# Kernel tuning notes

Measured on AMD Instinct MI355X. Metric: run time of the kernel, lower is better.

The kernel has to match this reference:

```python
"""Hybrid interleaved decoder trunk: Mamba-2 SSD layers alternate with stick-breaking attention layers.

Layer i uses token mixer (i mod 2): even layers = Mamba-2 SSD (grouped B/C, causal depthwise conv on x/B/C,
SiLU output gate, chunked scan), odd layers = stick-breaking attention (sigmoid breaks, log-space cumulative
sums, strictly causal, no positional encoding). Every layer is followed by a gated ConvFFN (causal depthwise
conv width 3 between up-projection and activation). Pre-RMSNorm on every sub-layer, plain residual adds,
final RMSNorm.

Input  x: (BATCH, SEQ, D_MODEL) float32
Output  : (BATCH, SEQ, D_MODEL)
"""
import jax, jax.numpy as jnp
from jax import lax
import numpy as np

D_MODEL = 1024
BATCH = 8
SEQ = 4096
DEPTH = 4

N_MIXERS = 2
N_SSD_LAYERS = (DEPTH + 1) // 2
N_SB_LAYERS = DEPTH // 2
NORM_EPS = 1e-6

SSD_EXPAND = 2
SSD_D_INNER = SSD_EXPAND * D_MODEL
SSD_HEAD_DIM = 64
SSD_HEADS = SSD_D_INNER // SSD_HEAD_DIM
SSD_GROUPS = 8
SSD_HEADS_PER_GROUP = SSD_HEADS // SSD_GROUPS
SSD_STATE = 128
SSD_CONV = 4
SSD_CHUNK = 128
SSD_CONV_DIM = SSD_D_INNER + 2 * SSD_GROUPS * SSD_STATE
SSD_IN_DIM = SSD_D_INNER + SSD_CONV_DIM + SSD_HEADS
SSD_DT_MIN = 1e-3
SSD_DT_MAX = 1e-1

SB_HEADS = 16
SB_HEAD_DIM = D_MODEL // SB_HEADS
SB_Q_BLOCK = 128

FFN_D_FF = 2816
FFN_CONV = 3


def rms_norm(x, g):
    xf = x.astype(jnp.float32)
    y = xf * lax.rsqrt(jnp.mean(xf * xf, axis=-1, keepdims=True) + NORM_EPS)
    return (y * g.astype(jnp.float32)).astype(x.dtype)


def causal_dwconv(u, w, b):
    width = w.shape[0]
    s = u.shape[1]
    up = jnp.pad(u, ((0, 0), (width - 1, 0), (0, 0)))
    return b + sum(w[k] * up[:, k:k + s] for k in range(width))


def ssd_chunked_scan(xdt, a, bm, cm):
    """xdt (B,S,H,P) dt-scaled inputs; a (B,S,H) float32 log-decay A*dt; bm, cm (B,S,G,N).
    Returns y (B,S,H,P) float32 with h_t = exp(a_t) h_{t-1} + B_t xdt_t^T, y_t = C_t h_t."""
    bsz, s = xdt.shape[:2]
    L, G, HG, P, N = SSD_CHUNK, SSD_GROUPS, SSD_HEADS_PER_GROUP, SSD_HEAD_DIM, SSD_STATE
    nc = s // L

    def to_chunks(t):
        t = t.reshape((bsz, nc, L) + t.shape[2:])
        return jnp.moveaxis(t, 1, 0)

    xc = to_chunks(xdt.reshape(bsz, s, G, HG, P))
    ac = to_chunks(a.reshape(bsz, s, G, HG))
    bc = to_chunks(bm)
    cc = to_chunks(cm)
    causal = jnp.tril(jnp.ones((L, L), dtype=bool))[None, :, :, None, None]

    def step(state, inp):
        x_c, a_c, b_c, c_c = inp
        acum = jnp.cumsum(a_c, axis=1)
        seg = acum[:, :, None] - acum[:, None, :]
        decay = jnp.exp(jnp.where(causal, seg, -jnp.inf))
        cb = jnp.einsum('btgn,bsgn->btsg', c_c, b_c)
        scores = cb[..., None] * decay
        y_diag = jnp.einsum('btsgh,bsghp->btghp', scores, x_c)
        y_off = jnp.einsum('btgn,bghpn->btghp', c_c, state) * jnp.exp(acum)[..., None]
        last = acum[:, -1]
        w_s = jnp.exp(last[:, None] - acum)
        new_state = (state * jnp.exp(last)[..., None, None]
                     + jnp.einsum('bsgn,bsghp->bghpn', b_c, x_c * w_s[..., None]))
        return new_state, (y_diag + y_off).astype(jnp.float32)

    state0 = jnp.zeros((bsz, G, HG, P, N), jnp.float32)
    _, ys = lax.scan(step, state0, (xc, ac, bc, cc))
    return jnp.moveaxis(ys, 0, 1).reshape(bsz, s, SSD_HEADS, P)


def ssd_mixer(h, w_in, conv_w, conv_b, dt_bias, a_log, d_skip, norm_g, w_out):
    bsz, s, _ = h.shape
    proj = h @ w_in
    z, xbc, dt = jnp.split(proj, [SSD_D_INNER, SSD_D_INNER + SSD_CONV_DIM], axis=-1)
    xbc = jax.nn.silu(causal_dwconv(xbc, conv_w, conv_b))
    xs, bm, cm = jnp.split(xbc, [SSD_D_INNER, SSD_D_INNER + SSD_GROUPS * SSD_STATE], axis=-1)
    xs = xs.reshape(bsz, s, SSD_HEADS, SSD_HEAD_DIM)
    bm = bm.reshape(bsz, s, SSD_GROUPS, SSD_STATE)
    cm = cm.reshape(bsz, s, SSD_GROUPS, SSD_STATE)
    dt = jax.nn.softplus(dt.astype(jnp.float32) + dt_bias.astype(jnp.float32))
    a = -jnp.exp(a_log.astype(jnp.float32)) * dt
    y = ssd_chunked_scan(xs * dt[..., None], a, bm, cm)
    y = y + d_skip[:, None] * xs
    y = y.reshape(bsz, s, SSD_D_INNER).astype(h.dtype)
    y = rms_norm(y * jax.nn.silu(z), norm_g)
    return y @ w_out


def stick_breaking_mixer(h, w_qkv, w_out):
    bsz, s, _ = h.shape
    qkv = (h @ w_qkv).reshape(bsz, s, 3, SB_HEADS, SB_HEAD_DIM)
    q = jnp.moveaxis(qkv[:, :, 0], 1, 2)
    k = jnp.moveaxis(qkv[:, :, 1], 1, 2)
    v = jnp.moveaxis(qkv[:, :, 2], 1, 2)
    scale = SB_HEAD_DIM ** -0.5
    outs = []
    for blk in range(s // SB_Q_BLOCK):
        q0 = blk * SB_Q_BLOCK
        kv_end = q0 + SB_Q_BLOCK
        logits = jnp.einsum('bhqd,bhkd->bhqk', q[:, :, q0:kv_end], k[:, :, :kv_end]).astype(jnp.float32) * scale
        qpos = q0 + jnp.arange(SB_Q_BLOCK)[:, None]
        kpos = jnp.arange(kv_end)[None, :]
        strict = kpos < qpos
        log_beta = jax.nn.log_sigmoid(logits)
        log_fail = jnp.where(strict, jax.nn.log_sigmoid(-logits), 0.0)
        suffix = lax.cumsum(log_fail, axis=3, reverse=True) - log_fail
        weights = jnp.where(strict, jnp.exp(log_beta + suffix), 0.0)
        outs.append(jnp.einsum('bhqk,bhkd->bhqd', weights.astype(v.dtype), v[:, :, :kv_end]))
    o = jnp.concatenate(outs, axis=2)
    o = jnp.moveaxis(o, 1, 2).reshape(bsz, s, D_MODEL)
    return o @ w_out


def conv_ffn(h, w_in, conv_w, conv_b, w_out):
    u = causal_dwconv(h @ w_in, conv_w, conv_b)
    gate, up = jnp.split(u, 2, axis=-1)
    return (jax.nn.silu(gate) * up) @ w_out


def setup_inputs(seed: int = 0) -> dict:
    key = jax.random.key(seed)
    ks = jax.random.split(key, 24)
    f32 = jnp.float32
    out_scale = (2.0 * DEPTH) ** -0.5

    def nrm(k, shape, scale):
        return jax.random.normal(k, shape, f32) * scale

    x = jax.random.normal(ks[0], (BATCH, SEQ, D_MODEL), f32)
    mix_norm = 1.0 + nrm(ks[1], (DEPTH, D_MODEL), 0.02)
    ffn_norm = 1.0 + nrm(ks[2], (DEPTH, D_MODEL), 0.02)
    final_norm = 1.0 + nrm(ks[3], (D_MODEL,), 0.02)

    ssd_w_in = nrm(ks[4], (N_SSD_LAYERS, D_MODEL, SSD_IN_DIM), D_MODEL ** -0.5)
    ssd_conv_w = nrm(ks[5], (N_SSD_LAYERS, SSD_CONV, SSD_CONV_DIM), SSD_CONV ** -0.5)
    ssd_conv_b = nrm(ks[6], (N_SSD_LAYERS, SSD_CONV_DIM), 0.02)
    u = jax.random.uniform(ks[7], (N_SSD_LAYERS, SSD_HEADS), f32)
    dt0 = jnp.exp(u * (np.log(SSD_DT_MAX) - np.log(SSD_DT_MIN)) + np.log(SSD_DT_MIN))
    ssd_dt_bias = dt0 + jnp.log(-jnp.expm1(-dt0))
    ssd_a_log = jnp.log(jax.random.uniform(ks[8], (N_SSD_LAYERS, SSD_HEADS), f32, 1.0, 16.0))
    ssd_d = 1.0 + nrm(ks[9], (N_SSD_LAYERS, SSD_HEADS), 0.1)
    ssd_norm = 1.0 + nrm(ks[10], (N_SSD_LAYERS, SSD_D_INNER), 0.02)
    ssd_w_out = nrm(ks[11], (N_SSD_LAYERS, SSD_D_INNER, D_MODEL), SSD_D_INNER ** -0.5 * out_scale)

    sb_w_qkv = nrm(ks[12], (N_SB_LAYERS, D_MODEL, 3 * D_MODEL), D_MODEL ** -0.5)
    sb_w_out = nrm(ks[13], (N_SB_LAYERS, D_MODEL, D_MODEL), D_MODEL ** -0.5 * out_scale)

    ffn_w_in = nrm(ks[14], (DEPTH, D_MODEL, 2 * FFN_D_FF), D_MODEL ** -0.5)
    ffn_conv_w = nrm(ks[15], (DEPTH, FFN_CONV, 2 * FFN_D_FF), FFN_CONV ** -0.5)
    ffn_conv_b = nrm(ks[16], (DEPTH, 2 * FFN_D_FF), 0.02)
    ffn_w_out = nrm(ks[17], (DEPTH, FFN_D_FF, D_MODEL), FFN_D_FF ** -0.5 * out_scale)

    return {"x": x, "mix_norm": mix_norm, "ffn_norm": ffn_norm, "final_norm": final_norm,
            "ssd_w_in": ssd_w_in, "ssd_conv_w": ssd_conv_w, "ssd_conv_b": ssd_conv_b,
            "ssd_dt_bias": ssd_dt_bias, "ssd_a_log": ssd_a_log, "ssd_d": ssd_d,
            "ssd_norm": ssd_norm, "ssd_w_out": ssd_w_out,
            "sb_w_qkv": sb_w_qkv, "sb_w_out": sb_w_out,
            "ffn_w_in": ffn_w_in, "ffn_conv_w": ffn_conv_w, "ffn_conv_b": ffn_conv_b,
            "ffn_w_out": ffn_w_out}


def reference(x, mix_norm, ffn_norm, final_norm,
              ssd_w_in, ssd_conv_w, ssd_conv_b, ssd_dt_bias, ssd_a_log, ssd_d, ssd_norm, ssd_w_out,
              sb_w_qkv, sb_w_out,
              ffn_w_in, ffn_conv_w, ffn_conv_b, ffn_w_out):
    for i in range(DEPTH):
        h = rms_norm(x, mix_norm[i])
        j = i // N_MIXERS
        if i % N_MIXERS == 0:
            x = x + ssd_mixer(h, ssd_w_in[j], ssd_conv_w[j], ssd_conv_b[j], ssd_dt_bias[j],
                              ssd_a_log[j], ssd_d[j], ssd_norm[j], ssd_w_out[j])
        else:
            x = x + stick_breaking_mixer(h, sb_w_qkv[j], sb_w_out[j])
        x = x + conv_ffn(rms_norm(x, ffn_norm[i]), ffn_w_in[i], ffn_conv_w[i], ffn_conv_b[i], ffn_w_out[i])
    return rms_norm(x, final_norm)
```

## Files before the change

### kernel.hip

```cpp
#include <hip/hip_runtime.h>
#include <hip/hip_cooperative_groups.h>
#include <cstdio>
#include <cstdint>
namespace cg = cooperative_groups;

#define LAS __attribute__((address_space(3)))
typedef unsigned short bf16_t;
typedef short bf16x8 __attribute__((ext_vector_type(8)));
typedef float f32x4 __attribute__((ext_vector_type(4)));
typedef float f32x16 __attribute__((ext_vector_type(16)));
typedef unsigned u32x4 __attribute__((ext_vector_type(4)));
typedef unsigned u32x2 __attribute__((ext_vector_type(2)));
typedef float f32x2_t __attribute__((ext_vector_type(2)));
typedef __bf16 bf16x2_t __attribute__((ext_vector_type(2)));

constexpr int T = 32768, SEQ = 4096, DM = 1024;
constexpr int SSD_DI = 2048, SSD_CONVD = 4096, SSD_IN = 6176, SSD_H = 32;
constexpr int FF = 2816;
constexpr float EPS = 1e-6f;
constexpr int NTHREADS = 512;

constexpr size_t MiB = 1u << 20;
constexpr size_t WS_BAR = 0;
constexpr size_t WS_SS0 = 128 * 1024;
// ... 293 lines not shown
#pragma unroll
            for (int n = 0; n < 2; ++n)
#pragma unroll
              for (int j = 0; j < 4; ++j) { const int c = colt + bj * HALF + 4 * n + j;
                Vt[((size_t)(b * 1024 + c)) * SEQ + s] = f2bf(acc[ai][bj][m][n][j]); } }
    }
  }
};

template <int HALO> struct ConvCarry {
  LAS float* carry;
  __device__ __forceinline__ void publish(const f32x4 (&acc)[2][2][4][2], int wr, int wc, int fr, int fq) const {
    if (fr >= 16 - HALO) {
#pragma unroll
      for (int ai = 0; ai < 2; ++ai)
#pragma unroll
        for (int bj = 0; bj < 2; ++bj)
#pragma unroll
          for (int n = 0; n < 2; ++n) *(LAS f32x4*)(carry + ((2 * ai + wr) * HALO + (fr - (16 - HALO))) * 256 + 128 * bj + 32 * wc + 8 * fq + 4 * n) = acc[ai][bj][3][n];
    }
    asm volatile("s_waitcnt lgkmcnt(0)" ::: "memory"); __builtin_amdgcn_s_barrier(); asm volatile("" ::: "memory");
  }
  template <int D> __device__ __forceinline__ f32x4 prev(const f32x4 (&acc)[2][2][4][2], int ai, int bj, int m, int n, int wr, int wc, int fr, int fq) const {
    f32x4 b;
    if (m == 0) { int B = 2 * ai + wr - 1; const bool none = B < 0; B = none ? 0 : B; int ri = HALO + fr - D; ri = ri > HALO - 1 ? HALO - 1 : ri;
      b = *(const LAS f32x4*)(carry + (B * HALO + ri) * 256 + 128 * bj + 32 * wc + 8 * fq + 4 * n);
      if (none) b = (f32x4){0.f, 0.f, 0.f, 0.f}; }
    else b = rot16x4<D>(acc[ai][bj][m - 1][n]);
    f32x4 r;
#pragma unroll
    for (int j = 0; j < 4; ++j) r[j] = __int_as_float(__builtin_amdgcn_update_dpp(__float_as_int(b[j]), __float_as_int(acc[ai][bj][m][n][j]), 0x110 + D, 0xf, 0xf, false));
    return r;
  }
};

struct EpiFfnIn {
  static constexpr bool PERM = true;
  bf16_t* O; const float* cw; const float* cb; ConvCarry<2> cc; const float* ssin; LAS float* rtab; LAS float* wtab; float* PB; float* UB;
  __device__ __forceinline__ void prefetch(const Unit& u, int lane, int w4) const {
    __builtin_amdgcn_global_load_lds((const unsigned*)(ssin + u.pm * 256 + 64 * w4 + lane), (LAS unsigned*)(rtab + 64 * w4), 4, 0, 0);
#pragma unroll
    for (int q = 0; q < 4; ++q) { const int ck = w4 + 4 * q, e = 64 * ck + lane, v = e >> 7, c = 128 * u.pn + (e & 127);
      const float* src = (v & 3) == 3 ? cb + (v >> 2) * FF + c : cw + ((v & 3) * 2 + (v >> 2)) * FF + c; __builtin_amdgcn_global_load_lds((const unsigned*)(src), (LAS unsigned*)(wtab + 64 * ck), 4, 0, 0); } }
  __device__ __forceinline__ void operator()(f32x4 (&acc)[2][2][4][2], const Unit& u, int wr, int wc, int fr_, int fq_) const {
    int fr = fr_, fq = fq_; asm volatile("" : "+v"(fr), "+v"(fq));
#pragma unroll
    for (int ai = 0; ai < 2; ++ai)
#pragma unroll
      for (int m = 0; m < 4; ++m) { const float rs = rsqrtf(ss_f(rtab[128 * ai + 64 * wr + 16 * m + fr]) * (1.f / DM) + EPS);
#pragma unroll
        for (int bj = 0; bj < 2; ++bj) { acc[ai][bj][m][0] *= rs; acc[ai][bj][m][1] *= rs; } }
    cc.publish(acc, wr, wc, fr, fq);
    const bool seq_start = ((u.pm * 256) & (SEQ - 1)) == 0;
    const int ch0 = 128 * u.pn + 32 * wc + 8 * fq;
    if (wr == 1 && fr >= 14) {
#pragma unroll
      for (int n = 0; n < 2; ++n) { float* ub = UB + ((size_t)u.pm * 2 + (fr - 14)) * (2 * FF) + ch0 + 4 * n; *(f32x4*)ub = acc[1][0][3][n]; *(f32x4*)(ub + FF) = acc[1][1][3][n]; } }
#pragma unroll
    for (int n = 0; n < 2; ++n) {
      const int ch = ch0 + 4 * n; const LAS float* wp = wtab + 32 * wc + 8 * fq + 4 * n;
      const f32x4 g0 = *(const LAS f32x4*)(wp), g1 = *(const LAS f32x4*)(wp + 128), g2 = *(const LAS f32x4*)(wp + 256), gb = *(const LAS f32x4*)(wp + 384);
      const f32x4 u0 = *(const LAS f32x4*)(wp + 512), u1 = *(const LAS f32x4*)(wp + 640), u2 = *(const LAS f32x4*)(wp + 768), ub = *(const LAS f32x4*)(wp + 896);
#pragma unroll
      for (int ai = 0; ai < 2; ++ai)
#pragma unroll
        for (int m = 0; m < 4; ++m) {
          const int i = 128 * ai + 64 * wr + 16 * m + fr; const int tok = u.pm * 256 + i;
          const f32x4 G1 = cc.prev<1>(acc, ai, 0, m, n, wr, wc, fr, fq), G2 = cc.prev<2>(acc, ai, 0, m, n, wr, wc, fr, fq);
          const f32x4 U1 = cc.prev<1>(acc, ai, 1, m, n, wr, wc, fr, fq), U2 = cc.prev<2>(acc, ai, 1, m, n, wr, wc, fr, fq);
          const f32x4 cg_ = gb + g2 * acc[ai][0][m][n] + g1 * G1 + g0 * G2;
          const f32x4 cu_ = ub + u2 * acc[ai][1][m][n] + u1 * U1 + u0 * U2;
          if (ai == 0 && m == 0 && !seq_start && wr == 0 && fr < 2) {
            float* pb = PB + ((size_t)u.pm * 2 + fr) * (2 * FF) + ch; *(f32x4*)pb = cg_; *(f32x4*)(pb + FF) = cu_;
          } else {
            u32x2 w; w.x = cvtpk(silu_f(cg_[0]) * cu_[0], silu_f(cg_[1]) * cu_[1]); w.y = cvtpk(silu_f(cg_[2]) * cu_[2], silu_f(cg_[3]) * cu_[3]);
            *(u32x2*)(O + (size_t)tok * FF + ch) = w;
          }
        }
      asm volatile("" ::: "memory");
    }
  }
};

struct EpiSsdIn {
  static constexpr bool PERM = true;
  bf16_t* Z; bf16_t* XBC; float* DT; const float* cw; const float* cb; const float* dtb; ConvCarry<3> cc; const float* ssin; LAS float* rtab; LAS float* wtab;
  __device__ __forceinline__ void prefetch(const Unit& u, int lane, int w4) const {
    { int tok = u.pm * 253 - 3 + 64 * w4 + lane; tok = tok < 0 ? 0 : (tok > T - 1 ? T - 1 : tok); __builtin_amdgcn_global_load_lds((const unsigned*)(ssin + tok), (LAS unsigned*)(rtab + 64 * w4), 4, 0, 0); }
    if (u.pn >= 8 && u.pn < 24) {
#pragma unroll
      for (int q = 0; q < 5; ++q) { const int ck = w4 + 4 * q, e = 64 * ck + lane, v = e >> 8, c = (u.pn - 8) * BM + (e & 255); const float* src = v == 4 ? cb + c : cw + v * SSD_CONVD + c; __builtin_amdgcn_global_load_lds((const unsigned*)(src), (LAS unsigned*)(wtab + 64 * ck), 4, 0, 0); } } }
  __device__ __forceinline__ void operator()(f32x4 (&acc)[2][2][4][2], const Unit& u, int wr, int wc, int fr_, int fq_) const {
    int fr = fr_, fq = fq_; asm volatile("" : "+v"(fr), "+v"(fq));
#pragma unroll
    for (int ai = 0; ai < 2; ++ai)
#pragma unroll
      for (int m = 0; m < 4; ++m) { const float rs = rsqrtf(ss_f(rtab[128 * ai + 64 * wr + 16 * m + fr]) * (1.f / DM) + EPS);
#pragma unroll
        for (int bj = 0; bj < 2; ++bj) { acc[ai][bj][m][0] *= rs; acc[ai][bj][m][1] *= rs; } }
    if (u.pn < 8) {
      const int col0 = u.pn * BM + wc * 32 + 8 * fq;
#pragma unroll
      for (int ai = 0; ai < 2; ++ai)
#pragma unroll
        for (int m = 0; m < 4; ++m) { const int i = 128 * ai + 64 * wr + 16 * m + fr; const int tok = u.pm * 253 - 3 + i;
          if (i >= 3 && tok < T) {
#pragma unroll
            for (int bj = 0; bj < 2; ++bj) { const f32x4 v0 = acc[ai][bj][m][0], v1 = acc[ai][bj][m][1]; u32x4 w; w.x = cvtpk(v0[0], v0[1]); w.y = cvtpk(v0[2], v0[3]); w.z = cvtpk(v1[0], v1[1]); w.w = cvtpk(v1[2], v1[3]);
              *(u32x4*)(Z + (size_t)tok * SSD_DI + col0 + bj * HALF) = w; } } }
    } else if (u.pn < 24) {
      cc.publish(acc, wr, wc, fr, fq);
      const int tlo = u.pm * 253 - 3; const bool has_bnd = tlo < 0 || (tlo & (SEQ - 1)) + 255 >= SEQ || (tlo & (SEQ - 1)) < 3;
      const int ch0 = (u.pn - 8) * BM + wc * 32 + 8 * fq;
#pragma unroll
      for (int bj = 0; bj < 2; ++bj)
#pragma unroll
        for (int n = 0; n < 2; ++n) {
          const int ch = ch0 + 128 * bj + 4 * n; const LAS float* wp = wtab + 128 * bj + 32 * wc + 8 * fq + 4 * n;
          const f32x4 w0 = *(const LAS f32x4*)(wp), w1 = *(const LAS f32x4*)(wp + 256), w2 = *(const LAS f32x4*)(wp + 512), w3 = *(const LAS f32x4*)(wp + 768), bb = *(const LAS f32x4*)(wp + 1024);
#pragma unroll
          for (int ai = 0; ai < 2; ++ai)
#pragma unroll
            for (int m = 0; m < 4; ++m) {
              const int i = 128 * ai + 64 * wr + 16 * m + fr; const int tok = u.pm * 253 - 3 + i; const int tb = tok & (SEQ - 1);
              f32x4 V1 = cc.prev<1>(acc, ai, bj, m, n, wr, wc, fr, fq), V2 = cc.prev<2>(acc, ai, bj, m, n, wr, wc, fr, fq), V3 = cc.prev<3>(acc, ai, bj, m, n, wr, wc, fr, fq);
              if (has_bnd) { const f32x4 zero = {0.f, 0.f, 0.f, 0.f}; if (tb < 1) V1 = zero; if (tb < 2) V2 = zero; if (tb < 3) V3 = zero; }
              const f32x4 c_ = bb + w3 * acc[ai][bj][m][n] + w2 * V1 + w1 * V2 + w0 * V3;
              u32x2 w; w.x = cvtpk(silu_f(c_[0]), silu_f(c_[1])); w.y = cvtpk(silu_f(c_[2]), silu_f(c_[3]));
              if (i >= 3 && tok < T) *(u32x2*)(XBC + (size_t)tok * SSD_CONVD + ch) = w;
            }
          asm volatile("" ::: "memory");
        }
    } else {
      if (wc == 0) {
#pragma unroll
        for (int n = 0; n < 2; ++n) { const int c = 8 * fq + 4 * n; const f32x4 bv = *(const f32x4*)(dtb + c);
#pragma unroll
          for (int ai = 0; ai < 2; ++ai)
#pragma unroll
            for (int m = 0; m < 4; ++m) { const int i = 128 * ai + 64 * wr + 16 * m + fr; const int tok = u.pm * 253 - 3 + i;
              f32x4 v = acc[ai][0][m][n] + bv;
#pragma unroll
              for (int j = 0; j < 4; ++j) v[j] = fmaxf(v[j], 0.f) + log1pf(__expf(-fabsf(v[j])));
              if (i >= 3 && tok < T) *(f32x4*)(DT + (size_t)tok * SSD_H + c) = v; } }
      }
    }
  }
};
}

__device__ __forceinline__ void transpose_item(const float* W, const float* gk, int K, int N, bf16_t* WT, int k0, int n0, int drow0, LAS float* scr, int lane) {
  f32x4 v[8];
#pragma unroll
  for (int i = 0; i < 8; ++i) v[i] = *(const f32x4*)(W + (size_t)(k0 + 8 * i + (lane >> 3)) * N + n0 + 4 * (lane & 7));
#pragma unroll
  for (int i = 0; i < 8; ++i) { const int kk = 8 * i + (lane >> 3); const float g = gk ? gk[k0 + kk] : 1.f; LAS float* d = scr + kk * 33 + 4 * (lane & 7);
    d[0] = v[i].x * g; d[1] = v[i].y * g; d[2] = v[i].z * g; d[3] = v[i].w * g; }
  asm volatile("s_waitcnt lgkmcnt(0)" ::: "memory");
  const int c = lane & 7;
#pragma unroll
  for (int j = 0; j < 4; ++j) { const int n = (lane >> 3) + 8 * j; const LAS float* s = scr + (8 * c) * 33 + n;
    u32x4 o; o.x = cvtpk(s[0 * 33], s[1 * 33]); o.y = cvtpk(s[2 * 33], s[3 * 33]); o.z = cvtpk(s[4 * 33], s[5 * 33]); o.w = cvtpk(s[6 * 33], s[7 * 33]);
    *(u32x4*)(WT + (size_t)(drow0 + n) * K + k0 + 8 * c) = o; }
  asm volatile("s_waitcnt lgkmcnt(0)" ::: "memory");
}
__device__ __forceinline__ void convert_weight(const float* W, const float* gk, int K, int N, bf16_t* WT, int kind, LAS float* scr, int gw, int ngw, int lane) {
  const int nblk = N / 32, items = (K / 64) * nblk;
  for (int it = gw; it < items; it += ngw) {
    const int kb = it / nblk, nb = it % nblk, n0 = nb * 32;
    int drow0 = n0;
    if (kind == 1) { drow0 = n0 < FF ? (256 * (n0 >> 7) + (n0 & 127)) : (256 * ((n0 - FF) >> 7) + 128 + ((n0 - FF) & 127)); }
    transpose_item(W, gk, K, N, WT, kb * 64, n0, drow0, scr, lane);
  }
}
__device__ __forceinline__ int pi32(int r) { return 16 * (r >> 4) + 8 * ((r >> 2) & 1) + 4 * ((r >> 3) & 1) + (r & 3); }
__device__ __forceinline__ void ssd_scan_phase(const Params& P, LAS unsigned char* lds, int layer_j, bf16_t* Gout, float* SSG) {
  constexpr int RS = 136;
  LAS bf16_t* Bs = (LAS bf16_t*)lds;
  LAS bf16_t* BwT = Bs + 128 * RS;
  LAS bf16_t* Cs = BwT + 128 * RS;
  LAS bf16_t* XT = Cs + 128 * RS;
  LAS bf16_t* St = XT + 64 * RS;
  LAS float* acum = (LAS float*)(St + 64 * RS);
  LAS float* dts = acum + 128;
  LAS float* wdec = dts + 128;
  LAS float* eacum = wdec + 128;
  LAS float* cfac = eacum + 128;
  const bf16_t* XBC = (const bf16_t*)(P.ws + WS_XBC); const bf16_t* Z = (const bf16_t*)(P.ws + WS_Z); const float* DT = (const float*)(P.ws + WS_DT);
  int tid0 = threadIdx.x; asm volatile("" : "+v"(tid0));
  const int wid = __builtin_amdgcn_readfirstlane(tid0 >> 6);
  const int tb = wid >> 1, pb = wid & 1;
#define SCAN_LANE() int tid = tid0; asm volatile("" : "+v"(tid)); const int lane = tid & 63, l32 = lane & 31, hh = lane >> 5; (void)l32; (void)hh
  for (int item = blockIdx.x; item < 256; item += gridDim.x) {
    const int b = item >> 5, hd = item & 31, grp = hd >> 2;
    const float Aneg = -__expf(P.ssd_a_log[layer_j * SSD_H + hd]), Dh = P.ssd_d[layer_j * SSD_H + hd];
    f32x16 st;
#pragma unroll
    for (int i = 0; i < 16; ++i) st[i] = 0.f;
    for (int e = tid0; e < 64 * RS / 2; e += NTHREADS) ((LAS unsigned*)St)[e] = 0u;
    const unsigned vo_bc0 = (unsigned)(tid0 >> 4) * 8192u + (unsigned)(2048 + grp * 128 + (tid0 & 15) * 8) * 2u;
    const unsigned vo_colb = (unsigned)(hd * 64 + 32 * pb + 8 * (tid0 & 3)) * 2u, vo_row = (unsigned)(32 * tb + ((tid0 & 63) >> 2));
    const unsigned vo_xq0 = vo_row * 8192u + vo_colb, vo_zq0 = vo_row * 4096u + vo_colb;
    const char* xbc_b = (const char*)XBC + (size_t)b * SEQ * 8192; const char* z_b = (const char*)Z + (size_t)b * SEQ * 4096; char* g_b = (char*)Gout + (size_t)b * SEQ * 4096;
    u32x4 vb[4], vc[4], xq[2], zq[2], xqn[2], zqn[2]; float d0 = 0.f, d1 = 0.f; float ssq_prev[2] = {0.f, 0.f};
#define SCAN_LOADS(T0, XQ, ZQ) do { const char* cb_ = xbc_b + (size_t)(T0) * 8192; const char* zb_ = z_b + (size_t)(T0) * 4096; unsigned vo_bc = vo_bc0, vo_xq = vo_xq0, vo_zq = vo_zq0; asm volatile("" : "+v"(vo_bc), "+v"(vo_xq), "+v"(vo_zq)); \
      d0 = DT[(size_t)(b * SEQ + (T0) + 2 * (tid0 & 63)) * SSD_H + hd]; d1 = DT[(size_t)(b * SEQ + (T0) + 2 * (tid0 & 63) + 1) * SSD_H + hd];     \
      _Pragma("unroll") for (int k = 0; k < 4; ++k) { vb[k] = *(const u32x4*)(cb_ + (size_t)(32 * k) * 8192 + vo_bc); vc[k] = *(const u32x4*)(cb_ + (size_t)(32 * k) * 8192 + 2048 + vo_bc); } \
      _Pragma("unroll") for (int k = 0; k < 2; ++k) { XQ[k] = *(const u32x4*)(cb_ + (size_t)(16 * k) * 8192 + vo_xq); ZQ[k] = *(const u32x4*)(zb_ + (size_t)(16 * k) * 4096 + vo_zq); } \
      } while (0)
    SCAN_LOADS(0, xq, zq);
    __builtin_amdgcn_s_waitcnt(0x0F70);
    for (int c = 0; c < 32; ++c) {
      const int t0 = b * SEQ + 128 * c;
      {
      { SCAN_LANE();
#pragma unroll
      for (int k = 0; k < 4; ++k) { const int s = (tid >> 4) + 32 * k, n8 = tid & 15; *(LAS u32x4*)(Bs + s * RS + n8 * 8) = vb[k]; *(LAS u32x4*)(Cs + s * RS + n8 * 8) = vc[k]; }
      if (wid == 0) {
        const int s0 = 2 * lane; const float a0 = Aneg * d0, a1 = Aneg * d1; float s = a0 + a1;
#pragma unroll
        for (int o = 1; o < 64; o <<= 1) { const float v = __shfl_up(s, o); if (lane >= o) s += v; }
        const float tot = __shfl(s, 63), bend = __shfl(s, (lane & ~15) | 15), c0 = s - a1;
        acum[s0] = c0; acum[s0 + 1] = s; dts[s0] = d0; dts[s0 + 1] = d1;
        wdec[s0] = __expf(tot - c0); wdec[s0 + 1] = __expf(tot - s); eacum[s0] = __expf(c0); eacum[s0 + 1] = __expf(s);
        cfac[s0] = __expf(bend - c0); cfac[s0 + 1] = __expf(bend - s);
      } }
      __syncthreads();
      { SCAN_LANE();
#pragma unroll
      for (int k = 0; k < 2; ++k) { const int s = 32 * tb + (lane >> 2) + 16 * k, p0 = 32 * pb + 8 * (lane & 3); const float dv = dts[s];
#pragma unroll
        for (int e = 0; e < 4; ++e) { XT[(p0 + 2 * e) * RS + s] = f2bf(bflo(xq[k][e]) * dv); XT[(p0 + 2 * e + 1) * RS + s] = f2bf(bfhi(xq[k][e]) * dv); } }
#pragma unroll
      for (int k = 0; k < 4; ++k) { const int id = tid + NTHREADS * k, n = id & 127, s8 = id >> 7; float bv[8];
#pragma unroll
        for (int j = 0; j < 8; ++j) bv[j] = bf2f(Bs[(8 * s8 + j) * RS + n]) * wdec[8 * s8 + j];
        u32x4 w; w.x = cvtpk(bv[0], bv[1]); w.y = cvtpk(bv[2], bv[3]); w.z = cvtpk(bv[4], bv[5]); w.w = cvtpk(bv[6], bv[7]);
        *(LAS u32x4*)(BwT + n * RS + 8 * s8) = w; } }
      __syncthreads();
      }
      if (c > 0) { SCAN_LANE(); if ((lane & 3) == 0) { float* sp = SSG + (t0 - 128) + 32 * tb + (lane >> 2); atomicAdd((int*)sp, ss_q(ssq_prev[0])); atomicAdd((int*)sp + 16, ss_q(ssq_prev[1])); } }
      if (c + 1 < 32) SCAN_LOADS(128 * (c + 1), xqn, zqn);
      f32x16 y;
      { SCAN_LANE();
#pragma unroll
      for (int i = 0; i < 16; ++i) y[i] = 0.f;
      bf16x8 cf[8];
      { const LAS bf16_t* cp = Cs + (32 * tb + l32) * RS + 8 * hh;
#pragma unroll
        for (int kk = 0; kk < 8; ++kk) cf[kk] = *(const LAS bf16x8*)(cp + 16 * kk); }
      { const LAS bf16_t* bp = St + (32 * pb + l32) * RS + 8 * hh;
        const int pt = wid & 1, nt = wid >> 1; const float dl = eacum[127];
#pragma unroll
        for (int i = 0; i < 16; ++i) st[i] *= dl;
        const LAS bf16_t* ap2 = XT + (32 * pt + l32) * RS + 8 * hh; const LAS bf16_t* bp2 = BwT + (32 * nt + l32) * RS + 8 * hh;
#pragma unroll
        for (int kk = 0; kk < 8; ++kk) { y = mfma32(cf[kk], *(const LAS bf16x8*)(bp + 16 * kk), y); st = mfma32(*(const LAS bf16x8*)(ap2 + 16 * kk), *(const LAS bf16x8*)(bp2 + 16 * kk), st); } }
#pragma unroll
      for (int i = 0; i < 16; ++i) y[i] *= eacum[32 * tb + 8 * (i >> 2) + 4 * hh + (i & 3)];
      const float at = acum[32 * tb + l32];
      f32x16 S0, S1;
#define SCAN_CB(SB) do { _Pragma("unroll") for (int i = 0; i < 16; ++i) { S0[i] = 0.f; S1[i] = 0.f; } \
        const LAS bf16_t* ap_ = Bs + (32 * (SB) + pi32(l32)) * RS + 8 * hh; \
        _Pragma("unroll") for (int kk = 0; kk < 8; kk += 2) { S0 = mfma32(*(const LAS bf16x8*)(ap_ + 16 * kk), cf[kk], S0); S1 = mfma32(*(const LAS bf16x8*)(ap_ + 16 * kk + 16), cf[kk + 1], S1); } } while (0)
      SCAN_CB(0);
      for (int sb = 0; sb <= tb; ++sb) {
        float sv[16];
#pragma unroll
        for (int i = 0; i < 16; ++i) sv[i] = S0[i] + S1[i];
        if (sb < tb) SCAN_CB(sb + 1);
        float pv[16];
        if (sb < tb) {
          const float rowf = __expf(at - acum[32 * sb + 31]);
#pragma unroll
          for (int i = 0; i < 16; ++i) pv[i] = sv[i] * (rowf * cfac[32 * sb + 16 * (i >> 3) + 8 * hh + (i & 7)]);
        } else {
#pragma unroll
          for (int i = 0; i < 16; ++i) { const int sl = 16 * (i >> 3) + 8 * hh + (i & 7); const float dec = __expf(at - acum[32 * sb + sl]); pv[i] = (sl <= l32) ? sv[i] * dec : 0.f; }
        }
        u32x4 p0, p1; p0.x = cvtpk(pv[0], pv[1]); p0.y = cvtpk(pv[2], pv[3]); p0.z = cvtpk(pv[4], pv[5]); p0.w = cvtpk(pv[6], pv[7]);
        p1.x = cvtpk(pv[8], pv[9]); p1.y = cvtpk(pv[10], pv[11]); p1.z = cvtpk(pv[12], pv[13]); p1.w = cvtpk(pv[14], pv[15]);
        const LAS bf16_t* xb = XT + (32 * pb + l32) * RS + 32 * sb + 8 * hh;
        y = mfma32(__builtin_bit_cast(bf16x8, p0), *(const LAS bf16x8*)(xb), y);
        y = mfma32(__builtin_bit_cast(bf16x8, p1), *(const LAS bf16x8*)(xb + 16), y);
      }
#undef SCAN_CB
      }
      __syncthreads();
      { SCAN_LANE();
      { const int pt = wid & 1, nt = wid >> 1;
#pragma unroll
        for (int i = 0; i < 16; ++i) St[(32 * pt + 8 * (i >> 2) + 4 * hh + (i & 3)) * RS + 32 * nt + l32] = f2bf(st[i]); }
      LAS float* ys = (LAS float*)BwT + wid * (32 * 34);
#pragma unroll
      for (int i = 0; i < 16; ++i) ys[(8 * (i >> 2) + 4 * hh + (i & 3)) * 34 + l32] = y[i];
      asm volatile("s_waitcnt lgkmcnt(0)" ::: "memory");
      char* gb_ = g_b + (size_t)(128 * c) * 4096; unsigned vo_zq = vo_zq0; asm volatile("" : "+v"(vo_zq));
#pragma unroll
      for (int k = 0; k < 2; ++k) { const int row = (lane >> 2) + 16 * k; const LAS f32x2_t* yp = (const LAS f32x2_t*)(ys + row * 34 + 8 * (lane & 3));
        float yv[8];
#pragma unroll
        for (int e = 0; e < 4; ++e) { const f32x2_t t2 = yp[e]; yv[2 * e] = t2.x; yv[2 * e + 1] = t2.y; }
        float gv[8]; float ssq = 0.f;
#pragma unroll
        for (int e = 0; e < 4; ++e) { gv[2 * e] = (yv[2 * e] + Dh * bflo(xq[k][e])) * silu_f(bflo(zq[k][e])); gv[2 * e + 1] = (yv[2 * e + 1] + Dh * bfhi(xq[k][e])) * silu_f(bfhi(zq[k][e]));
          ssq += gv[2 * e] * gv[2 * e] + gv[2 * e + 1] * gv[2 * e + 1]; }
        u32x4 w; w.x = cvtpk(gv[0], gv[1]); w.y = cvtpk(gv[2], gv[3]); w.z = cvtpk(gv[4], gv[5]); w.w = cvtpk(gv[6], gv[7]);
        *(u32x4*)(gb_ + (size_t)(16 * k) * 4096 + vo_zq) = w;
        ssq += __shfl_xor(ssq, 1); ssq += __shfl_xor(ssq, 2);
        ssq_prev[k] = ssq; }
      }
#pragma unroll
      for (int k = 0; k < 2; ++k) { xq[k] = xqn[k]; zq[k] = zqn[k]; }
    }
    { SCAN_LANE(); if ((lane & 3) == 0) { float* sp = SSG + (b * SEQ + 128 * 31) + 32 * tb + (lane >> 2); atomicAdd((int*)sp, ss_q(ssq_prev[0])); atomicAdd((int*)sp + 16, ss_q(ssq_prev[1])); } }
#undef SCAN_LOADS
#undef SCAN_LANE
    __syncthreads();
  }
}

__device__ __forceinline__ void sb_attn_phase(const Params& P) {
  const bf16_t* Q = (const bf16_t*)(P.ws + WS_Q); const bf16_t* Kb = (const bf16_t*)(P.ws + WS_K); const bf16_t* Vt = (const bf16_t*)(P.ws + WS_VT); bf16_t* O = (bf16_t*)(P.ws + WS_O);
  int tid = threadIdx.x; asm volatile("" : "+v"(tid));
  const int lane = tid & 63, wid = __builtin_amdgcn_readfirstlane(tid >> 6), l32 = lane & 31, hh = lane >> 5;
  const int gw = blockIdx.x * 8 + wid, ngw = gridDim.x * 8;
  for (int item = gw; item < 8 * 16 * 128; item += ngw) {
    const int qt = 127 - (item >> 7), bh = item & 127, b = bh >> 4, h = bh & 15;
    const int q0 = 32 * qt; const size_t rowbase = (size_t)b * SEQ;
    bf16x8 qf[4];
#pragma unroll
    for (int d0 = 0; d0 < 4; ++d0) qf[d0] = *(const bf16x8*)(Q + (rowbase + q0 + l32) * DM + h * 64 + 16 * d0 + 8 * hh);
    f32x16 o0, o1;
#pragma unroll
    for (int i = 0; i < 16; ++i) { o0[i] = 0.f; o1[i] = 0.f; }
    float R = 0.f;
    const bf16_t* vbase = Vt + ((size_t)(bh * 64 + l32)) * SEQ + 8 * hh;
    const bf16_t* kbase = Kb + (rowbase + pi32(l32)) * DM + h * 64 + 8 * hh;
    bf16x8 kn[4];
#pragma unroll
    for (int d0 = 0; d0 < 4; ++d0) kn[d0] = *(const bf16x8*)(kbase + (size_t)q0 * DM + 16 * d0);
    for (int kb = q0; kb >= 0; kb -= 32) {
      f32x16 S;
#pragma unroll
      for (int i = 0; i < 16; ++i) S[i] = 0.f;
      bf16x8 kf[4], vf[4];
#pragma unroll
      for (int d0 = 0; d0 < 4; ++d0) kf[d0] = kn[d0];
      { const bf16_t* vp = vbase + kb;
        vf[0] = *(const bf16x8*)(vp); vf[1] = *(const bf16x8*)(vp + 16); vf[2] = *(const bf16x8*)(vp + 32 * SEQ); vf[3] = *(const bf16x8*)(vp + 32 * SEQ + 16); }
      if (kb >= 32) {
#pragma unroll
        for (int d0 = 0; d0 < 4; ++d0) kn[d0] = *(const bf16x8*)(kbase + (size_t)(kb - 32) * DM + 16 * d0); }
#pragma unroll
      for (int d0 = 0; d0 < 4; ++d0) S = mfma32(kf[d0], qf[d0], S);
      float lb[16], lf[16]; float g0 = 0.f, g1 = 0.f;
#pragma unroll
      for (int i = 0; i < 16; ++i) { const float L = S[i]; const int kl = 16 * (i >> 3) + 8 * hh + (i & 7); const bool ok = (kb < q0) || (kl < l32);
        const float sp = __logf(1.f + __expf(-fabsf(L)));
        lb[i] = fminf(L, 0.f) - sp; const float f = ok ? (lb[i] - L) : 0.f; lf[i] = f; if (i < 8) g0 += f; else g1 += f;
        if (!ok) lb[i] = -1e30f; }
      const float h0 = __shfl_xor(g0, 32), h1 = __shfl_xor(g1, 32);
      const float after0 = hh == 0 ? (h0 + g1 + h1) : (h1 + g1);
      const float after1 = hh == 0 ? h1 : 0.f;
      float pw[16]; float run = after0 + R;
#pragma unroll
      for (int i = 7; i >= 0; --i) { pw[i] = __expf(lb[i] + run); run += lf[i]; }
      run = after1 + R;
#pragma unroll
      for (int i = 15; i >= 8; --i) { pw[i] = __expf(lb[i] + run); run += lf[i]; }
      R += (g0 + g1) + (h0 + h1);
      u32x4 p0, p1; p0.x = cvtpk(pw[0], pw[1]); p0.y = cvtpk(pw[2], pw[3]); p0.z = cvtpk(pw[4], pw[5]); p0.w = cvtpk(pw[6], pw[7]);
      p1.x = cvtpk(pw[8], pw[9]); p1.y = cvtpk(pw[10], pw[11]); p1.z = cvtpk(pw[12], pw[13]); p1.w = cvtpk(pw[14], pw[15]);
      o0 = mfma32(__builtin_bit_cast(bf16x8, p0), vf[0], o0);
      o0 = mfma32(__builtin_bit_cast(bf16x8, p1), vf[1], o0);
      o1 = mfma32(__builtin_bit_cast(bf16x8, p0), vf[2], o1);
      o1 = mfma32(__builtin_bit_cast(bf16x8, p1), vf[3], o1);
      if (__all(R < -104.f)) break;
    }
#pragma unroll
    for (int i = 0; i < 16; ++i) { bf16_t* op = O + (rowbase + q0 + 8 * (i >> 2) + 4 * hh + (i & 3)) * DM + h * 64 + l32; op[0] = f2bf(o0[i]); op[32] = f2bf(o1[i]); }
  }
}

struct WaveId { int lane, wid, gw, ngw; };
__device__ __forceinline__ WaveId wave_id() { int tid = threadIdx.x; asm volatile("" : "+v"(tid)); WaveId w; w.lane = tid & 63; w.wid = __builtin_amdgcn_readfirstlane(tid >> 6); w.gw = blockIdx.x * 8 + w.wid; w.ngw = gridDim.x * 8; return w; }
__device__ __forceinline__ void prologue_phase(const float* x, bf16_t* XB, float* ss0) { const WaveId w = wave_id();
  for (int m = w.gw; m < T; m += w.ngw) { const f32x4* xr = (const f32x4*)(x + (size_t)m * DM) + w.lane; u32x2* hrow = (u32x2*)(XB + (size_t)m * DM); float s = 0.f;
#pragma unroll
    for (int j = 0; j < 4; ++j) { const f32x4 v = xr[64 * j]; s += (v.x * v.x + v.y * v.y) + (v.z * v.z + v.w * v.w); u32x2 h; h.x = cvtpk(v.x, v.y); h.y = cvtpk(v.z, v.w); hrow[w.lane + 64 * j] = h; }
    s = wave_sum(s); if (w.lane == 0) ((int*)ss0)[m] = ss_q(s); } }
__device__ __forceinline__ void final_norm_phase(const bf16_t* XB, float* out, const float* g, const float* ss) { const WaveId w = wave_id();
  for (int m = w.gw; m < T; m += w.ngw) { const u32x2* hrow = (const u32x2*)(XB + (size_t)m * DM); f32x4* orow = (f32x4*)(out + (size_t)m * DM) + w.lane;
    const f32x4* gr = (const f32x4*)g + w.lane; const float rstd = rsqrtf(ss_f(ss[m]) * (1.f / DM) + EPS);
#pragma unroll
    for (int j = 0; j < 4; ++j) { const u32x2 h = hrow[w.lane + 64 * j]; const f32x4 v = {bflo(h.x), bfhi(h.x), bflo(h.y), bfhi(h.y)}; orow[64 * j] = v * rstd * gr[64 * j]; } } }
__device__ __forceinline__ void zero_phase(float* a, float* b) { int tid = threadIdx.x; asm volatile("" : "+v"(tid));
  for (int i = blockIdx.x * NTHREADS + tid; i < T; i += gridDim.x * NTHREADS) { a[i] = 0.f; if (b) b[i] = 0.f; } }
__device__ __forceinline__ void convert_phase(const float* W, const float* gk, int K, int N, bf16_t* WT, int kind, LAS unsigned char* lds, int& cum) { const WaveId w = wave_id();
  const int rot = cum % w.ngw, first = w.gw >= rot ? w.gw - rot : w.gw + w.ngw - rot;
  convert_weight(W, gk, K, N, WT, kind, (LAS float*)(lds + w.wid * 16384), first, w.ngw, w.lane); cum += (K / 64) * (N / 32); }
__device__ __forceinline__ void convert_mixer(const Params& P, int layer, bf16_t* Wmi, bf16_t* Wmo, LAS unsigned char* lds, int& cum) {
  const int j = layer >> 1;
  if ((layer & 1) == 0) {
    convert_phase(P.ssd_w_in + (size_t)j * DM * SSD_IN, P.mix_norm + layer * DM, DM, SSD_IN, Wmi, 0, lds, cum);
    convert_phase(P.ssd_w_out + (size_t)j * SSD_DI * DM, P.ssd_norm + j * SSD_DI, SSD_DI, DM, Wmo, 0, lds, cum);
  } else {
    convert_phase(P.sb_w_qkv + (size_t)j * DM * 3 * DM, P.mix_norm + layer * DM, DM, 3 * DM, Wmi, 0, lds, cum);
    convert_phase(P.sb_w_out + (size_t)j * DM * DM, nullptr, DM, DM, Wmo, 0, lds, cum);
  }
}

__device__ __forceinline__ void ffn_fixup_tile(int pm, const float* PB, const float* UB, const float* cw, bf16_t* A) {
  if (pm == 0 || (pm & 15) == 0) return;
  int tid = threadIdx.x; asm volatile("" : "+v"(tid));
  for (int it = tid; it < 2 * (FF / 4); it += NTHREADS) {
    const int q = it % (FF / 4), r = it / (FF / 4), c = 4 * q;
    const float* pb = PB + ((size_t)pm * 2 + r) * (2 * FF) + c; const float* ub = UB + ((size_t)(pm - 1) * 2) * (2 * FF) + c;
    f32x4 g = *(const f32x4*)pb, uu = *(const f32x4*)(pb + FF);
    const f32x4 g0 = *(const f32x4*)(cw + c), g1 = *(const f32x4*)(cw + 2 * FF + c), u0 = *(const f32x4*)(cw + FF + c), u1 = *(const f32x4*)(cw + 3 * FF + c);
    const f32x4 pg254 = *(const f32x4*)ub, pu254 = *(const f32x4*)(ub + FF), pg255 = *(const f32x4*)(ub + 2 * FF), pu255 = *(const f32x4*)(ub + 3 * FF);
    if (r == 0) { g += g1 * pg255 + g0 * pg254; uu += u1 * pu255 + u0 * pu254; }
    else        { g += g0 * pg255;              uu += u0 * pu255; }
    u32x2 w; w.x = cvtpk(silu_f(g[0]) * uu[0], silu_f(g[1]) * uu[1]); w.y = cvtpk(silu_f(g[2]) * uu[2], silu_f(g[3]) * uu[3]);
    *(u32x2*)(A + (size_t)(pm * 256 + r) * FF + c) = w;
  }
}

__global__ void __launch_bounds__(NTHREADS, 2) fwd_megakernel(Params P) {
  extern __shared__ __attribute__((aligned(16))) unsigned char lds_raw[];
  LAS unsigned char* lds = (LAS unsigned char*)lds_raw;
  cg::grid_group grid = cg::this_grid();
  const int G = gridDim.x;
  unsigned char* ws = P.ws;
  bf16_t* Wmi = (bf16_t*)(ws + WS_WMI); bf16_t* Wmo = (bf16_t*)(ws + WS_WMO); bf16_t* Wfi = (bf16_t*)(ws + WS_WFI); bf16_t* Wfo = (bf16_t*)(ws + WS_WFO);
  bf16_t* H = (bf16_t*)(ws + WS_H);
  float* SS0 = (float*)(ws + WS_SS0); float* SS1 = (float*)(ws + WS_SS1); float* SSG = (float*)(ws + WS_SSG);
  LAS float* carry = (LAS float*)(lds + RING_BYTES);
  LAS float* rtab = (LAS float*)(lds + RING_BYTES + 12288);
  LAS float* wtab = (LAS float*)(lds + RING_BYTES + 13312);
  volatile LAS unsigned* bst = (volatile LAS unsigned*)(lds + LDS_BYTES - 64);
  if (threadIdx.x < 2) bst[threadIdx.x] = 0u;
  __syncthreads();
  const XcdBarrier bar = xcd_barrier_post((unsigned*)(ws + WS_BAR), bst);
#define GSYNC() xcd_barrier(bar)

  prologue_phase(P.x, H, SS0);
  zero_phase(SS1, SSG);
  { int cum = 0; convert_mixer(P, 0, Wmi, Wmo, lds, cum);
    convert_phase(P.ffn_w_in, P.ffn_norm, DM, 2 * FF, Wfi, 1, lds, cum);
    convert_phase(P.ffn_w_out, nullptr, FF, DM, Wfo, 0, lds, cum); }
  GSYNC();
  if (G == 0x7fffffff) grid.sync();

  for (int layer = 0; layer < 4; ++layer) {
    const int j = layer >> 1; const bool is_ssd = (layer & 1) == 0;
    if (layer > 0) zero_phase(SS1, nullptr);
    if (is_ssd) {
      { pg8::Gemm g{H, Wmi, 130, 25, DM, 253, -3}; pg8::StaticOrder S; S.init(130, 25, G, blockIdx.x);
        pg8::EpiSsdIn E{(bf16_t*)(ws + WS_Z), (bf16_t*)(ws + WS_XBC), (float*)(ws + WS_DT), P.ssd_conv_w + (size_t)j * 4 * SSD_CONVD, P.ssd_conv_b + (size_t)j * SSD_CONVD, P.ssd_dt_bias + j * SSD_H, {carry}, SS0, rtab, wtab};
        pg8::gemm_phase(lds, g, S, E); }
      GSYNC();
      ssd_scan_phase(P, lds, j, (bf16_t*)(ws + WS_Z), SSG);
      if (layer > 0) { int cum = 0; convert_phase(P.ffn_w_out + (size_t)layer * FF * DM, nullptr, FF, DM, Wfo, 0, lds, cum); }
      GSYNC();
      { pg8::Gemm g{(const bf16_t*)(ws + WS_Z), Wmo, 128, 4, SSD_DI, 256, 0}; pg8::StaticOrder S; S.init(128, 4, G, blockIdx.x);
        pg8::EpiRes E{H, SS1, SSG, rtab}; pg8::gemm_phase(lds, g, S, E); }
      GSYNC();
    } else {
      { pg8::Gemm g{H, Wmi, 128, 12, DM, 256, 0}; pg8::StaticOrder S; S.init(128, 12, G, blockIdx.x);
        pg8::EpiQkv E{(bf16_t*)(ws + WS_Q), (bf16_t*)(ws + WS_K), (bf16_t*)(ws + WS_VT), SS0, rtab}; pg8::gemm_phase(lds, g, S, E); }
      GSYNC();
      sb_attn_phase(P);
      { int cum = 0; convert_phase(P.ffn_w_out + (size_t)layer * FF * DM, nullptr, FF, DM, Wfo, 0, lds, cum); }
      GSYNC();
      { pg8::Gemm g{(const bf16_t*)(ws + WS_O), Wmo, 128, 4, DM, 256, 0}; pg8::StaticOrder S; S.init(128, 4, G, blockIdx.x);
        pg8::EpiRes E{H, SS1, nullptr, rtab}; pg8::gemm_phase(lds, g, S, E); }
      GSYNC();
    }
    zero_phase(SS0, SSG);
    { pg8::Gemm g{H, Wfi, 128, 22, DM, 256, 0}; pg8::StaticOrder S; S.init(128, 22, G, blockIdx.x);
      pg8::EpiFfnIn E{(bf16_t*)(ws + WS_A), P.ffn_conv_w + (size_t)layer * 3 * 2 * FF, P.ffn_conv_b + (size_t)layer * 2 * FF, {carry}, SS1, rtab, wtab, (float*)(ws + WS_PB), (float*)(ws + WS_UB)}; pg8::gemm_phase(lds, g, S, E); }
    GSYNC();
    { pg8::Gemm g{(const bf16_t*)(ws + WS_A), Wfo, 128, 4, FF, 256, 0}; pg8::StaticOrder S; S.init(128, 4, G, blockIdx.x);
      { pg8::Unit fu; for (int i = 0; S.next(i, fu); ++i) ffn_fixup_tile(fu.pm, (const float*)(ws + WS_PB), (const float*)(ws + WS_UB), P.ffn_conv_w + (size_t)layer * 3 * 2 * FF, (bf16_t*)(ws + WS_A));
        asm volatile("s_waitcnt vmcnt(0)" ::: "memory"); __syncthreads(); }
      pg8::EpiRes E{H, SS0, nullptr, rtab}; pg8::gemm_phase(lds, g, S, E); }
    if (layer < 3) {
      int cum = 0; convert_mixer(P, layer + 1, Wmi, Wmo, lds, cum);
      convert_phase(P.ffn_w_in + (size_t)(layer + 1) * DM * 2 * FF, P.ffn_norm + (layer + 1) * DM, DM, 2 * FF, Wfi, 1, lds, cum);
    }
    GSYNC();
  }
  final_norm_phase(H, P.out, P.final_norm, SS0);
}

extern "C" void kernel_launch(void* const* d_in, const int* in_sizes, int n_in, void* d_out, int out_size, void* d_ws, size_t ws_size, hipStream_t stream) {
  static int grid_blocks = 0;
  if (!grid_blocks) {
    if (n_in != 18 || out_size != T * DM || ws_size < WS_END) { fprintf(stderr, "kernel_launch: unexpected shapes (n_in %d out %d ws %zu)\n", n_in, out_size, ws_size); grid_blocks = -1; return; }
    int dev = 0, cus = 0, per_cu = 0;
    (void)hipGetDevice(&dev);
    (void)hipDeviceGetAttribute(&cus, hipDeviceAttributeMultiprocessorCount, dev);
    (void)hipFuncSetAttribute((const void*)fwd_megakernel, hipFuncAttributeMaxDynamicSharedMemorySize, LDS_BYTES);
    (void)hipOccupancyMaxActiveBlocksPerMultiprocessor(&per_cu, (const void*)fwd_megakernel, NTHREADS, LDS_BYTES);
    if (per_cu < 1) per_cu = 1;
    grid_blocks = cus * per_cu;
  }
  if (grid_blocks < 0) return;
  Params p{};
  p.x = (const float*)d_in[0]; p.mix_norm = (const float*)d_in[1]; p.ffn_norm = (const float*)d_in[2]; p.final_norm = (const float*)d_in[3];
  p.ssd_w_in = (const float*)d_in[4]; p.ssd_conv_w = (const float*)d_in[5]; p.ssd_conv_b = (const float*)d_in[6]; p.ssd_dt_bias = (const float*)d_in[7];
  p.ssd_a_log = (const float*)d_in[8]; p.ssd_d = (const float*)d_in[9]; p.ssd_norm = (const float*)d_in[10]; p.ssd_w_out = (const float*)d_in[11];
  p.sb_w_qkv = (const float*)d_in[12]; p.sb_w_out = (const float*)d_in[13]; p.ffn_w_in = (const float*)d_in[14]; p.ffn_conv_w = (const float*)d_in[15];
  p.ffn_conv_b = (const float*)d_in[16]; p.ffn_w_out = (const float*)d_in[17];
  p.out = (float*)d_out; p.ws = (unsigned char*)d_ws;
  (void)hipMemsetAsync((char*)d_ws + WS_BAR, 0, 65536, stream);
  void* args[] = {&p};
  hipError_t e = hipLaunchCooperativeKernel((const void*)fwd_megakernel, dim3(grid_blocks), dim3(NTHREADS), args, LDS_BYTES, stream);
  if (e != hipSuccess) fprintf(stderr, "cooperative launch failed: %s (grid %d)\n", hipGetErrorString(e), grid_blocks);
}
```

Before: 5.454 ms.

## Double-buffer SSD scan decay tables and use nontemporal loads/stores for streaming data

```diff
diff --git a/kernel.hip b/kernel.hip
--- a/kernel.hip
+++ b/kernel.hip
@@ -469,7 +469,7 @@
 __device__ __forceinline__ void transpose_item(const float* W, const float* gk, int K, int N, bf16_t* WT, int k0, int n0, int drow0, LAS float* scr, int lane) {
   f32x4 v[8];
 #pragma unroll
-  for (int i = 0; i < 8; ++i) v[i] = *(const f32x4*)(W + (size_t)(k0 + 8 * i + (lane >> 3)) * N + n0 + 4 * (lane & 7));
+  for (int i = 0; i < 8; ++i) v[i] = __builtin_nontemporal_load((const f32x4*)(W + (size_t)(k0 + 8 * i + (lane >> 3)) * N + n0 + 4 * (lane & 7)));
 #pragma unroll
   for (int i = 0; i < 8; ++i) { const int kk = 8 * i + (lane >> 3); const float g = gk ? gk[k0 + kk] : 1.f; LAS float* d = scr + kk * 33 + 4 * (lane & 7);
     d[0] = v[i].x * g; d[1] = v[i].y * g; d[2] = v[i].z * g; d[3] = v[i].w * g; }
@@ -498,11 +498,7 @@
   LAS bf16_t* Cs = BwT + 128 * RS;
   LAS bf16_t* XT = Cs + 128 * RS;
   LAS bf16_t* St = XT + 64 * RS;
-  LAS float* acum = (LAS float*)(St + 64 * RS);
-  LAS float* dts = acum + 128;
-  LAS float* wdec = dts + 128;
-  LAS float* eacum = wdec + 128;
-  LAS float* cfac = eacum + 128;
+  LAS float* tab0 = (LAS float*)(St + 64 * RS);
   const bf16_t* XBC = (const bf16_t*)(P.ws + WS_XBC); const bf16_t* Z = (const bf16_t*)(P.ws + WS_Z); const float* DT = (const float*)(P.ws + WS_DT);
   int tid0 = threadIdx.x; asm volatile("" : "+v"(tid0));
   const int wid = __builtin_amdgcn_readfirstlane(tid0 >> 6);
@@ -525,23 +521,23 @@
       _Pragma("unroll") for (int k = 0; k < 4; ++k) { vb[k] = *(const u32x4*)(cb_ + (size_t)(32 * k) * 8192 + vo_bc); vc[k] = *(const u32x4*)(cb_ + (size_t)(32 * k) * 8192 + 2048 + vo_bc); } \
       _Pragma("unroll") for (int k = 0; k < 2; ++k) { XQ[k] = *(const u32x4*)(cb_ + (size_t)(16 * k) * 8192 + vo_xq); ZQ[k] = *(const u32x4*)(zb_ + (size_t)(16 * k) * 4096 + vo_zq); } \
       } while (0)
+#define SCAN_TABLES(TB_) do { LAS float* ta_ = (TB_); const int ln_ = tid0 & 63, s0 = 2 * ln_; const float a0 = Aneg * d0, a1 = Aneg * d1; float s = a0 + a1; \
+      _Pragma("unroll") for (int o = 1; o < 64; o <<= 1) { const float v = __shfl_up(s, o); if (ln_ >= o) s += v; } \
+      const float tot = __shfl(s, 63), bend = __shfl(s, (ln_ & ~15) | 15), c0 = s - a1; \
+      ta_[s0] = c0; ta_[s0 + 1] = s; ta_[128 + s0] = d0; ta_[128 + s0 + 1] = d1; \
+      ta_[256 + s0] = __expf(tot - c0); ta_[256 + s0 + 1] = __expf(tot - s); ta_[384 + s0] = __expf(c0); ta_[384 + s0 + 1] = __expf(s); \
+      ta_[512 + s0] = __expf(bend - c0); ta_[512 + s0 + 1] = __expf(bend - s); } while (0)
     SCAN_LOADS(0, xq, zq);
     __builtin_amdgcn_s_waitcnt(0x0F70);
+    if (wid == 0) SCAN_TABLES(tab0);
     for (int c = 0; c < 32; ++c) {
       const int t0 = b * SEQ + 128 * c;
+      LAS float* acum = tab0 + (c & 1) * 640; LAS float* dts = acum + 128; LAS float* wdec = acum + 256; LAS float* eacum = acum + 384; LAS float* cfac = acum + 512;
       {
       { SCAN_LANE();
 #pragma unroll
       for (int k = 0; k < 4; ++k) { const int s = (tid >> 4) + 32 * k, n8 = tid & 15; *(LAS u32x4*)(Bs + s * RS + n8 * 8) = vb[k]; *(LAS u32x4*)(Cs + s * RS + n8 * 8) = vc[k]; }
-      if (wid == 0) {
-        const int s0 = 2 * lane; const float a0 = Aneg * d0, a1 = Aneg * d1; float s = a0 + a1;
-#pragma unroll
-        for (int o = 1; o < 64; o <<= 1) { const float v = __shfl_up(s, o); if (lane >= o) s += v; }
-        const float tot = __shfl(s, 63), bend = __shfl(s, (lane & ~15) | 15), c0 = s - a1;
-        acum[s0] = c0; acum[s0 + 1] = s; dts[s0] = d0; dts[s0 + 1] = d1;
-        wdec[s0] = __expf(tot - c0); wdec[s0 + 1] = __expf(tot - s); eacum[s0] = __expf(c0); eacum[s0 + 1] = __expf(s);
-        cfac[s0] = __expf(bend - c0); cfac[s0 + 1] = __expf(bend - s);
-      } }
+      }
       __syncthreads();
       { SCAN_LANE();
 #pragma unroll
@@ -603,6 +599,7 @@
       }
 #undef SCAN_CB
       }
+      if (wid == 0 && c + 1 < 32) SCAN_TABLES(tab0 + ((c + 1) & 1) * 640);
       __syncthreads();
       { SCAN_LANE();
       { const int pt = wid & 1, nt = wid >> 1;
@@ -633,6 +630,7 @@
     { SCAN_LANE(); if ((lane & 3) == 0) { float* sp = SSG + (b * SEQ + 128 * 31) + 32 * tb + (lane >> 2); atomicAdd((int*)sp, ss_q(ssq_prev[0])); atomicAdd((int*)sp + 16, ss_q(ssq_prev[1])); } }
 #undef SCAN_LOADS
 #undef SCAN_LANE
+#undef SCAN_TABLES
     __syncthreads();
   }
 }
@@ -705,13 +703,13 @@
 __device__ __forceinline__ void prologue_phase(const float* x, bf16_t* XB, float* ss0) { const WaveId w = wave_id();
   for (int m = w.gw; m < T; m += w.ngw) { const f32x4* xr = (const f32x4*)(x + (size_t)m * DM) + w.lane; u32x2* hrow = (u32x2*)(XB + (size_t)m * DM); float s = 0.f;
 #pragma unroll
-    for (int j = 0; j < 4; ++j) { const f32x4 v = xr[64 * j]; s += (v.x * v.x + v.y * v.y) + (v.z * v.z + v.w * v.w); u32x2 h; h.x = cvtpk(v.x, v.y); h.y = cvtpk(v.z, v.w); hrow[w.lane + 64 * j] = h; }
+    for (int j = 0; j < 4; ++j) { const f32x4 v = __builtin_nontemporal_load(xr + 64 * j); s += (v.x * v.x + v.y * v.y) + (v.z * v.z + v.w * v.w); u32x2 h; h.x = cvtpk(v.x, v.y); h.y = cvtpk(v.z, v.w); hrow[w.lane + 64 * j] = h; }
     s = wave_sum(s); if (w.lane == 0) ((int*)ss0)[m] = ss_q(s); } }
 __device__ __forceinline__ void final_norm_phase(const bf16_t* XB, float* out, const float* g, const float* ss) { const WaveId w = wave_id();
   for (int m = w.gw; m < T; m += w.ngw) { const u32x2* hrow = (const u32x2*)(XB + (size_t)m * DM); f32x4* orow = (f32x4*)(out + (size_t)m * DM) + w.lane;
     const f32x4* gr = (const f32x4*)g + w.lane; const float rstd = rsqrtf(ss_f(ss[m]) * (1.f / DM) + EPS);
 #pragma unroll
-    for (int j = 0; j < 4; ++j) { const u32x2 h = hrow[w.lane + 64 * j]; const f32x4 v = {bflo(h.x), bfhi(h.x), bflo(h.y), bfhi(h.y)}; orow[64 * j] = v * rstd * gr[64 * j]; } } }
+    for (int j = 0; j < 4; ++j) { const u32x2 h = hrow[w.lane + 64 * j]; const f32x4 v = {bflo(h.x), bfhi(h.x), bflo(h.y), bfhi(h.y)}; __builtin_nontemporal_store(v * rstd * gr[64 * j], orow + 64 * j); } } }
 __device__ __forceinline__ void zero_phase(float* a, float* b) { int tid = threadIdx.x; asm volatile("" : "+v"(tid));
   for (int i = blockIdx.x * NTHREADS + tid; i < T; i += gridDim.x * NTHREADS) { a[i] = 0.f; if (b) b[i] = 0.f; } }
 __device__ __forceinline__ void convert_phase(const float* W, const float* gk, int K, int N, bf16_t* WT, int kind, LAS unsigned char* lds, int& cum) { const WaveId w = wave_id();
```

Result: no change. 5.374 ms (-1.5%).
